# Optimization experiments

Measured on AMD Instinct MI355X. Metric: run time of the kernel, lower is better.

The kernel has to match this reference:

```python
import math
import jax, jax.numpy as jnp
from jax import lax
import numpy as np

D_MODEL = 1024
BATCH = 8
SEQ = 2048
DEPTH = 2

GRID_W = 64
CTX_LEN = 256
HEAD_DIM = 64
ROPE_FREQS_PER_AXIS = HEAD_DIM // 4
ROPE_BASE = 10000.0
EPS = 1e-6
FNET_GROUPS = 8
FNET_GROUP_DIM = 64
FNET_WIDTH = FNET_GROUPS * FNET_GROUP_DIM
RET_HEADS = 4
RET_QK_DIM = HEAD_DIM
RET_V_DIM = 2 * HEAD_DIM
RET_CHUNK = 128
DIFF_HEADS = 4
DIFF_QK_DIM = HEAD_DIM
DIFF_V_DIM = 2 * HEAD_DIM
Q_BLOCK = 128
N_BRANCHES = 3
N_EXPERTS = 16
EC_FACTOR = 2
EXPERT_HIDDEN = 2 * D_MODEL
N_MOD = 6
IN_WIDTHS = (FNET_WIDTH,
             RET_HEADS * RET_QK_DIM, RET_HEADS * RET_QK_DIM, RET_HEADS * RET_V_DIM, RET_HEADS * RET_V_DIM,
             DIFF_HEADS * 2 * DIFF_QK_DIM, DIFF_HEADS * 2 * DIFF_QK_DIM, DIFF_HEADS * DIFF_V_DIM,
             N_BRANCHES * D_MODEL)
IN_WIDTH = sum(IN_WIDTHS)
IN_SPLITS = tuple(int(s) for s in np.cumsum(IN_WIDTHS)[:-1])


def rms_norm(x, gain=None):
    xf = x.astype(jnp.float32)
    y = xf * lax.rsqrt(jnp.mean(xf * xf, axis=-1, keepdims=True) + EPS)
    if gain is not None:
        y = y * gain.astype(jnp.float32)
    return y.astype(x.dtype)


def head_layer_norm(o):
    mu = jnp.mean(o, axis=-1, keepdims=True)
    var = jnp.mean(jnp.square(o - mu), axis=-1, keepdims=True)
    return (o - mu) * lax.rsqrt(var + EPS)


def modulation(cvec, w_mod, b_mod):
    m = jax.nn.silu(cvec) @ w_mod + b_mod
    return jnp.split(m[..., None, :], N_MOD, axis=-1)


def adaln(h, shift, scale):
    return h * (1.0 + scale) + shift


def axial_rope(rows):
    row = jnp.repeat(jnp.arange(rows, dtype=jnp.float32), GRID_W)
    col = jnp.tile(jnp.arange(GRID_W, dtype=jnp.float32), rows)
    inv = ROPE_BASE ** (-jnp.arange(ROPE_FREQS_PER_AXIS, dtype=jnp.float32) / ROPE_FREQS_PER_AXIS)
    ang = jnp.concatenate([row[:, None] * inv, col[:, None] * inv], axis=-1)
    return jnp.cos(ang), jnp.sin(ang)


def apply_rope(x, cos, sin):
    shape = (cos.shape[0],) + (1,) * (x.ndim - 3) + (cos.shape[-1],)
    c = cos.reshape(shape).astype(x.dtype)
    s = sin.reshape(shape).astype(x.dtype)
    x1, x2 = jnp.split(x, 2, axis=-1)
    return jnp.concatenate([x1 * c - x2 * s, x2 * c + x1 * s], axis=-1)


def mixer_inputs(h, w_in, q_gain, k_gain, rope):
    B, N, _ = h.shape
    fo, rq, rk, rv, rg, dq, dk, dv, gates = jnp.split(h @ w_in, IN_SPLITS, axis=-1)
    rq = rq.reshape(B, N, RET_HEADS, RET_QK_DIM) * (RET_QK_DIM ** -0.5)
    rk = rk.reshape(B, N, RET_HEADS, RET_QK_DIM)
    rv = rv.reshape(B, N, RET_HEADS, RET_V_DIM)
    dq = rms_norm(dq.reshape(B, N, DIFF_HEADS, 2, DIFF_QK_DIM), q_gain)
    dk = rms_norm(dk.reshape(B, N, DIFF_HEADS, 2, DIFF_QK_DIM), k_gain)
    dv = dv.reshape(B, N, DIFF_HEADS, DIFF_V_DIM)
    if rope is not None:
        cos, sin = rope
        rq, rk = apply_rope(rq, cos, sin), apply_rope(rk, cos, sin)
        dq, dk = apply_rope(dq, cos, sin), apply_rope(dk, cos, sin)
    return fo, (rq, rk, rv, rg), (dq, dk, dv), gates


def fourier_mix(u):
    B, N, _ = u.shape
    g = u.reshape(B, N, FNET_GROUPS, FNET_GROUP_DIM).astype(jnp.float32)
    f = jnp.fft.fft2(g, axes=(1, 3), norm='ortho').real
    return f.reshape(B, N, FNET_WIDTH).astype(u.dtype)


def retention_scan(q, k, v, log_gamma, state0, include_diag):
    B, N, H, _ = q.shape
    dv = v.shape[-1]
    n_chunks = N // RET_CHUNK

    def to_chunks(t):
        return t.astype(jnp.float32).reshape(B, n_chunks, RET_CHUNK, H, t.shape[-1]).transpose(1, 0, 3, 2, 4)

    qc, kc, vc = to_chunks(q), to_chunks(k), to_chunks(v)
    lg = log_gamma.astype(jnp.float32)
    pos = jnp.arange(RET_CHUNK, dtype=jnp.float32)
    rel = pos[:, None] - pos[None, :]
    keep = (rel >= 0) if include_diag else (rel > 0)
    intra_decay = jnp.where(keep, jnp.exp(lg[:, None, None] * jnp.maximum(rel, 0.0)), 0.0)
    q_decay = jnp.exp(lg[:, None] * (pos + 1.0))[..., None]
    k_decay = jnp.exp(lg[:, None] * (RET_CHUNK - 1.0 - pos))[..., None]
    chunk_decay = jnp.exp(lg * RET_CHUNK)[:, None, None]

    def step(state, blk):
        qb, kb, vb = blk
        scores = jnp.einsum('bhid,bhjd->bhij', qb, kb) * intra_decay
        out = (jnp.einsum('bhij,bhje->bhie', scores, vb)
               + jnp.einsum('bhid,bhde->bhie', qb * q_decay, state))
        state = state * chunk_decay + jnp.einsum('bhjd,bhje->bhde', kb * k_decay, vb)
        return state, out

    state, out = lax.scan(step, state0.astype(jnp.float32), (qc, kc, vc))
    return out.transpose(1, 0, 3, 2, 4).reshape(B, N, H, dv), state


def bidirectional_retention(q, k, v, decays, state_f, state_b):
    out_f, s_f = retention_scan(q, k, v, decays[0], state_f, True)
    out_b, s_b = retention_scan(q[:, ::-1], k[:, ::-1], v[:, ::-1], decays[1], state_b, False)
    return out_f + out_b[:, ::-1], s_f, s_b


def retention_final_states(k, v, decays):
    N = k.shape[1]
    pos = jnp.arange(N, dtype=jnp.float32)
    lg = decays.astype(jnp.float32)
    w_f = jnp.exp(lg[0][None, :] * (N - 1.0 - pos)[:, None])
    w_b = jnp.exp(lg[1][None, :] * pos[:, None])
    kf, vf = k.astype(jnp.float32), v.astype(jnp.float32)
    s_f = jnp.einsum('nh,bnhd,bnhe->bhde', w_f, kf, vf)
    s_b = jnp.einsum('nh,bnhd,bnhe->bhde', w_b, kf, vf)
    return s_f, s_b


def retention_output(o, rg):
    B, N = o.shape[:2]
    return head_layer_norm(o).reshape(B, N, -1).astype(rg.dtype) * jax.nn.silu(rg)


def diff_attention_block(q, k, v, lam):
    s = jnp.einsum('bqhcd,bkhcd->bhcqk', q, k).astype(jnp.float32) * (DIFF_QK_DIM ** -0.5)
    p = jax.nn.softmax(s, axis=-1)
    a = p[:, :, 0] - lam * p[:, :, 1]
    return jnp.einsum('bhqk,bkhe->bqhe', a.astype(v.dtype), v)


def blockwise_diff_attention(q, k, v, lam):
    B, N = q.shape[:2]
    nq = N // Q_BLOCK
    qb = jnp.moveaxis(q.reshape((B, nq, Q_BLOCK) + q.shape[2:]), 1, 0)
    out = lax.map(lambda blk: diff_attention_block(blk, k, v, lam), qb)
    return jnp.moveaxis(out, 0, 1).reshape(B, N, DIFF_HEADS, DIFF_V_DIM)


def diff_output(o, lam_init):
    B, N = o.shape[:2]
    return (rms_norm(o) * (1.0 - lam_init)).reshape(B, N, -1)


def merge_branches(fo, ro, do, gate_logits, w_fo, w_ro, w_do, w_o):
    g_f, g_r, g_d = jnp.split(jax.nn.sigmoid(gate_logits), N_BRANCHES, axis=-1)
    return (g_f * (fo @ w_fo) + g_r * (ro @ w_ro) + g_d * (do @ w_do)) @ w_o


def expert_choice_moe(h, w_router, w_gate, w_up, w_down):
    B, N, D = h.shape
    cap = EC_FACTOR * N // N_EXPERTS
    aff = jax.nn.softmax((h @ w_router).astype(jnp.float32), axis=-1)
    top_w, top_idx = lax.top_k(jnp.swapaxes(aff, 1, 2), cap)
    xs = jax.vmap(lambda hb, ib: hb[ib])(h, top_idx)
    hid = jax.nn.silu(jnp.einsum('becd,edf->becf', xs, w_gate)) * jnp.einsum('becd,edf->becf', xs, w_up)
    ye = jnp.einsum('becf,efd->becd', hid, w_down) * top_w[..., None].astype(h.dtype)
    return jax.vmap(lambda ib, yb: jnp.zeros((N, D), yb.dtype).at[ib.reshape(-1)].add(yb.reshape(-1, D)))(top_idx, ye)


def setup_inputs(seed: int = 0) -> dict:
    key = jax.random.key(seed)
    ks = jax.random.split(key, 24)

    def normal(k, shape, scale):
        return jax.random.normal(k, shape, jnp.float32) * scale

    base_decay = jnp.asarray(np.log(1.0 - 2.0 ** (-5.0 - np.arange(RET_HEADS))), jnp.float32)
    mix_width = FNET_WIDTH
    return {
        'x': normal(ks[0], (BATCH, SEQ, D_MODEL), 1.0),
        'c': normal(ks[1], (BATCH, D_MODEL), 1.0),
        'ctx': normal(ks[2], (BATCH, CTX_LEN, D_MODEL), 1.0),
        'c_ctx': normal(ks[3], (D_MODEL,), 1.0),
        'w_mod': normal(ks[4], (DEPTH, D_MODEL, N_MOD * D_MODEL), 0.5 * D_MODEL ** -0.5),
        'b_mod': normal(ks[5], (DEPTH, N_MOD * D_MODEL), 0.02),
        'g_attn': 1.0 + normal(ks[6], (DEPTH, D_MODEL), 0.02),
        'g_ffn': 1.0 + normal(ks[7], (DEPTH, D_MODEL), 0.02),
        'w_in': normal(ks[8], (DEPTH, D_MODEL, IN_WIDTH), D_MODEL ** -0.5),
        'ret_decay': base_decay * (1.0 + normal(ks[9], (DEPTH, 2, RET_HEADS), 0.05)),
        'diff_qn': 1.0 + normal(ks[10], (DEPTH, DIFF_QK_DIM), 0.02),
        'diff_kn': 1.0 + normal(ks[11], (DEPTH, DIFF_QK_DIM), 0.02),
        'diff_lambda': normal(ks[12], (DEPTH, 4, DIFF_QK_DIM), 0.1),
        'w_fnet_o': normal(ks[13], (DEPTH, mix_width, D_MODEL), mix_width ** -0.5),
        'w_ret_o': normal(ks[14], (DEPTH, RET_HEADS * RET_V_DIM, D_MODEL), (RET_HEADS * RET_V_DIM) ** -0.5),
        'w_diff_o': normal(ks[15], (DEPTH, DIFF_HEADS * DIFF_V_DIM, D_MODEL), (DIFF_HEADS * DIFF_V_DIM) ** -0.5),
        'w_out': normal(ks[16], (DEPTH, D_MODEL, D_MODEL), D_MODEL ** -0.5),
        'w_router': normal(ks[17], (DEPTH, D_MODEL, N_EXPERTS), D_MODEL ** -0.5),
        'w_exp_gate': normal(ks[18], (DEPTH, N_EXPERTS, D_MODEL, EXPERT_HIDDEN), D_MODEL ** -0.5),
        'w_exp_up': normal(ks[19], (DEPTH, N_EXPERTS, D_MODEL, EXPERT_HIDDEN), D_MODEL ** -0.5),
        'w_exp_down': normal(ks[20], (DEPTH, N_EXPERTS, EXPERT_HIDDEN, D_MODEL), EXPERT_HIDDEN ** -0.5),
    }


def reference(x, c, ctx, c_ctx, w_mod, b_mod, g_attn, g_ffn, w_in, ret_decay, diff_qn, diff_kn, diff_lambda,
              w_fnet_o, w_ret_o, w_diff_o, w_out, w_router, w_exp_gate, w_exp_up, w_exp_down):
    B, N, _ = x.shape
    ROWS = N // GRID_W
    rope = axial_rope(ROWS)
    xc = ctx
    zero_state = jnp.zeros((B, RET_HEADS, RET_QK_DIM, RET_V_DIM), jnp.float32)
    for layer in range(DEPTH):
        last = layer == DEPTH - 1
        lam_init = 0.8 - 0.6 * math.exp(-0.3 * layer)
        lq1, lk1, lq2, lk2 = diff_lambda[layer].astype(jnp.float32)
        lam = jnp.exp(jnp.sum(lq1 * lk1)) - jnp.exp(jnp.sum(lq2 * lk2)) + lam_init
        mx = modulation(c, w_mod[layer], b_mod[layer])
        mc = modulation(c_ctx, w_mod[layer], b_mod[layer])
        decays = ret_decay[layer]
        branch_w = (w_fnet_o[layer], w_ret_o[layer], w_diff_o[layer], w_out[layer])
        moe_w = (w_router[layer], w_exp_gate[layer], w_exp_up[layer], w_exp_down[layer])

        hc = adaln(rms_norm(xc, g_attn[layer]), mc[0], mc[1])
        fc, (rqc, rkc, rvc, rgc), (dqc, dkc, dvc), gates_c = mixer_inputs(hc, w_in[layer], diff_qn[layer], diff_kn[layer], None)
        if last:
            s_f, s_b = retention_final_states(rkc, rvc, decays)
        else:
            ro_c, s_f, s_b = bidirectional_retention(rqc, rkc, rvc, decays, zero_state, zero_state)
            do_c = diff_attention_block(dqc, dkc, dvc, lam)
            mix_c = merge_branches(fourier_mix(fc), retention_output(ro_c, rgc), diff_output(do_c, lam_init), gates_c, *branch_w)
            xc_next = xc + mc[2] * mix_c
            h2c = adaln(rms_norm(xc_next, g_ffn[layer]), mc[3], mc[4])
            xc_next = xc_next + mc[5] * expert_choice_moe(h2c, *moe_w)

        h = adaln(rms_norm(x, g_attn[layer]), mx[0], mx[1])
# ... rest of the reference not shown
```

## Files before the change

### kernel.hip

```cpp
#include <hip/hip_runtime.h>
#include <cstdio>
#include <cstdint>

#ifndef PROBE_MASK
#define PROBE_MASK 0
#endif
#ifndef MK_MULTI_LAUNCH
#define MK_MULTI_LAUNCH 0
#endif

#define GAS __attribute__((address_space(1)))
#define LAS __attribute__((address_space(3)))
typedef unsigned short bf16;
typedef short bf16x8 __attribute__((ext_vector_type(8)));
typedef short s16x4 __attribute__((ext_vector_type(4)));
typedef float f32x4 __attribute__((ext_vector_type(4)));
typedef float f32x16 __attribute__((ext_vector_type(16)));
typedef unsigned u32x4 __attribute__((ext_vector_type(4)));
typedef unsigned u32x2 __attribute__((ext_vector_type(2)));
typedef float f32x2_t __attribute__((ext_vector_type(2)));
typedef __bf16 bf16x2_t __attribute__((ext_vector_type(2)));

constexpr int D = 1024, NB = 8, SEQ = 2048, CTX = 256, DEPTH = 2, GRIDW = 64;
constexpr int TC = NB * CTX, TL = NB * SEQ, TA = TC + TL;
// ... 346 lines not shown
        __syncthreads();
    }
    {
        int base = 0;
        for (int layer = 0; layer < DEPTH; ++layer) {
            transpose_matrix(F, inp(F, IN_WIN) + (size_t)layer * D * INW, INW, 512, D, NPROJ, (bf16*)(F.ws + WS_WIN + layer * WIN_L), MapId{0}, base);
            transpose_matrix(F, inp(F, IN_WFO) + (size_t)layer * 512 * D, D, 0, 512, D, (bf16*)(F.ws + WS_WFO + (layer * 3 + 0) * WMG_ONE), MapId{0}, base);
            transpose_matrix(F, inp(F, IN_WRO) + (size_t)layer * 512 * D, D, 0, 512, D, (bf16*)(F.ws + WS_WFO + (layer * 3 + 1) * WMG_ONE), MapId{0}, base);
            transpose_matrix(F, inp(F, IN_WDO) + (size_t)layer * 512 * D, D, 0, 512, D, (bf16*)(F.ws + WS_WFO + (layer * 3 + 2) * WMG_ONE), MapId{0}, base);
            transpose_matrix(F, inp(F, IN_WOUT) + (size_t)layer * D * D, D, 0, D, D, (bf16*)(F.ws + WS_WOUT + layer * WOUT_L), MapId{0}, base);
        }
    }
    convert_expert_weights(F, 0);
}

__device__ __forceinline__ void phase_norm(Frame& F, int layer) {
    const int gw = F.vcu * 8 + F.wave, NGW = F.G * 8, lane = F.lane;
    const bool fin = layer == DEPTH; const int r_lo = (layer >= DEPTH - 1) ? (fin ? TC : 0) : 0;
    float* XR = (float*)(F.ws + WS_XR); const int* INV = (const int*)(F.ws + WS_INV); const bf16* YE = (const bf16*)(F.ws + WS_YE); bf16* HB = (bf16*)(F.ws + WS_HB);
    for (int r = r_lo + gw; r < TA; r += NGW) {
        const int v = vec_of_row(r);
        f32x4 x[4];
        if (layer == 0) { const float* src = r < TC ? inp(F, IN_CTX) + (size_t)r * D : inp(F, IN_X) + (size_t)(r - TC) * D;
#pragma unroll
            for (int j = 0; j < 4; ++j) x[j] = *(const f32x4*)(src + 4 * lane + 256 * j);
        } else {
            const float* src = XR + (size_t)r * D;
#pragma unroll
            for (int j = 0; j < 4; ++j) x[j] = *(const f32x4*)(src + 4 * lane + 256 * j);
            if (!(layer == DEPTH - 1 + 1 && false)) {
                const bool has_moe = !(layer == 1 && r < TC && false);
                if (has_moe) {
                    f32x4 s[4];
#pragma unroll
                    for (int j = 0; j < 4; ++j) s[j] = (f32x4){0.f, 0.f, 0.f, 0.f};
                    const int* inv = INV + (size_t)r * 16;
                    for (int e = 0; e < NE; ++e) { const int slot = __builtin_amdgcn_readfirstlane(inv[e]);
                        if (slot >= 0) { const bf16* y = YE + (size_t)slot * D;
#pragma unroll
                            for (int j = 0; j < 4; ++j) { const u32x2 w = *(const u32x2*)(y + 4 * lane + 256 * j); s[j] += (f32x4){bflo(w.x), bfhi(w.x), bflo(w.y), bfhi(w.y)}; } } }
                    const float* m5 = mod_ptr(F, layer - 1, v, 5);
#pragma unroll
                    for (int j = 0; j < 4; ++j) x[j] += *(const f32x4*)(m5 + 4 * lane + 256 * j) * s[j];
                }
            }
        }
        if (fin) {
#pragma unroll
            for (int j = 0; j < 4; ++j) *(f32x4*)(F.out + (size_t)(r - TC) * D + 4 * lane + 256 * j) = x[j];
            continue;
        }
        if (layer > 0) {
#pragma unroll
            for (int j = 0; j < 4; ++j) *(f32x4*)(XR + (size_t)r * D + 4 * lane + 256 * j) = x[j];
        }
        float ss = 0.f;
#pragma unroll
        for (int j = 0; j < 4; ++j) ss += (x[j].x * x[j].x + x[j].y * x[j].y) + (x[j].z * x[j].z + x[j].w * x[j].w);
        const float rinv = __builtin_amdgcn_rsqf(wave_sum(ss) * (1.0f / D) + EPS);
        const float* g = inp(F, IN_GATTN) + (size_t)layer * D; const float* sh = mod_ptr(F, layer, v, 0); const float* scl = mod_ptr(F, layer, v, 1);
#pragma unroll
        for (int j = 0; j < 4; ++j) { const int k = 4 * lane + 256 * j; const f32x4 gv = *(const f32x4*)(g + k), sv = *(const f32x4*)(sh + k), cv = *(const f32x4*)(scl + k);
            const f32x4 y = (x[j] * rinv * gv) * (cv + 1.0f) + sv;
            u32x2 w; w.x = pk2(y.x, y.y); w.y = pk2(y.z, y.w); *(u32x2*)(HB + (size_t)r * D + k) = w; }
    }
}

using pg8::Unit; using pg8::Acc;
struct SchedGrid {
    int nM, nN, G, c; const char* A; const char* B; size_t a_tile, b_tile; int pm_per_group; size_t b_group;
    __device__ __forceinline__ bool next(int i, Unit& u) const {
        int pm, pn; if (c < 0 || !pg8::grid_order((long)i * G + c, nM, nN, pm, pn)) return false;
        u.pm = pm; u.pn = pn; u.tag = 0; u.A = A + (size_t)pm * a_tile; u.B = B + (size_t)pn * b_tile + (pm_per_group ? (size_t)(pm / pm_per_group) * b_group : 0); return true; }
};
struct SchedMerge {
    int nM, nN, G, c; const char* A; const char* B; size_t a_seg, b_seg, a_tile, b_tile;
    __device__ __forceinline__ bool next(int i, Unit& u) const {
        const int t = i / 3, seg = i - 3 * t; int pm, pn; if (!pg8::grid_order((long)t * G + c, nM, nN, pm, pn)) return false;
        u.pm = pm; u.pn = pn; u.tag = seg; u.A = A + (size_t)seg * a_seg + (size_t)pm * a_tile; u.B = B + (size_t)seg * b_seg + (size_t)pn * b_tile; return true; }
};

struct EpiBf16 {
    static constexpr bool PERM = true;
    bf16* C; int ldc;
    __device__ __forceinline__ void operator()(Acc& acc, const Unit& u, int wr, int wc, int fr, int fq) const {
        const int row0 = u.pm * 256 + wr * 64 + fr, col0 = u.pn * 256 + wc * 32 + 8 * fq;
#pragma unroll
        for (int ai = 0; ai < 2; ++ai)
#pragma unroll
            for (int m = 0; m < 4; ++m) { bf16* rowp = C + (size_t)(row0 + ai * 128 + m * 16) * ldc + col0;
#pragma unroll
                for (int bj = 0; bj < 2; ++bj) { const f32x4 v0 = acc[ai][bj][m][0], v1 = acc[ai][bj][m][1];
                    u32x4 w; w.x = pk2(v0[0], v0[1]); w.y = pk2(v0[2], v0[3]); w.z = pk2(v1[0], v1[1]); w.w = pk2(v1[2], v1[3]);
                    *(u32x4*)(rowp + bj * 128) = w; } }
        pg8::zero_acc(acc);
    }
};
struct EpiGT {
    static constexpr bool PERM = true;
    bf16* GT; bf16* GTC;
    __device__ __forceinline__ void operator()(Acc& acc, const Unit& u, int wr, int wc, int fr, int fq) const {
        const int tok0 = u.pn * 256;
        bf16* base; int pitch, nseq, n0;
        if (tok0 < TC) { const int b = tok0 / CTX; base = GTC + (size_t)b * 512 * 512; pitch = 512; nseq = CTX; n0 = tok0 - b * CTX; }
        else { const int t = tok0 - TC, b = t / SEQ; base = GT + (size_t)b * 512 * 4096; pitch = 4096; nseq = SEQ; n0 = t - b * SEQ; }
        const int crow0 = u.pm * 256 + wr * 64 + fr, ccol0 = wc * 32 + 8 * fq;
#pragma unroll
        for (int ai = 0; ai < 2; ++ai)
#pragma unroll
            for (int m = 0; m < 4; ++m) { const int c = crow0 + ai * 128 + m * 16, part = c >> 9, ch = c & 511;
                bf16* rowp = base + (size_t)ch * pitch + part * nseq + n0 + ccol0;
#pragma unroll
                for (int bj = 0; bj < 2; ++bj) { const f32x4 v0 = acc[ai][bj][m][0], v1 = acc[ai][bj][m][1];
                    u32x4 w; w.x = pk2(v0[0], v0[1]); w.y = pk2(v0[2], v0[3]); w.z = pk2(v1[0], v1[1]); w.w = pk2(v1[2], v1[3]);
                    *(u32x4*)(rowp + bj * 128) = w; } }
        pg8::zero_acc(acc);
    }
};
struct EpiDFT {
    static constexpr bool PERM = true;
    bf16* FO; int nseq; int row_base0;
    __device__ __forceinline__ void operator()(Acc& acc, const Unit& u, int wr, int wc, int fr, int fq) const {
        const int k0 = u.pm * 256 + wr * 64 + fr, b = (u.pn * 256) >> 9, ch0 = ((u.pn * 256) & 511) + wc * 32 + 8 * fq;
        bf16* base = FO + (size_t)(row_base0 + b * nseq + k0) * 512 + ch0;
#pragma unroll
        for (int ai = 0; ai < 2; ++ai)
#pragma unroll
            for (int m = 0; m < 4; ++m) { bf16* rowp = base + (size_t)(ai * 128 + m * 16) * 512;
#pragma unroll
                for (int bj = 0; bj < 2; ++bj) { const f32x4 v0 = acc[ai][bj][m][0], v1 = acc[ai][bj][m][1];
                    u32x4 w; w.x = pk2(v0[0], v0[1]); w.y = pk2(v0[2], v0[3]); w.z = pk2(v1[0], v1[1]); w.w = pk2(v1[2], v1[3]);
                    *(u32x4*)(rowp + bj * 128) = w; } }
        pg8::zero_acc(acc);
    }
};
struct EpiMerge {
    static constexpr bool PERM = true;
    const bf16* PROJ; bf16* MIXB; int row_off;
    __device__ __forceinline__ void operator()(Acc& acc, const Unit& u, int wr, int wc, int fr, int fq) const {
        const int row0 = row_off + u.pm * 256 + wr * 64 + fr, col0 = u.pn * 256 + wc * 32 + 8 * fq, seg = u.tag;
#pragma unroll
        for (int ai = 0; ai < 2; ++ai)
#pragma unroll
            for (int m = 0; m < 4; ++m) { const size_t row = (size_t)(row0 + ai * 128 + m * 16);
#pragma unroll
                for (int bj = 0; bj < 2; ++bj) { const int col = col0 + bj * 128;
                    const u32x4 ga = *(const u32x4*)(PROJ + row * NPROJ + C_GATE + seg * 1024 + col);
                    float f[8];
                    if (seg < 2) { const u32x4 gb = *(const u32x4*)(PROJ + row * NPROJ + C_GATE + (seg + 1) * 1024 + col);
#pragma unroll
                        for (int q = 0; q < 4; ++q) { const float a0 = bflo(ga[q]), a1 = bfhi(ga[q]), b0 = bflo(gb[q]), b1 = bfhi(gb[q]);
                            f[2 * q] = (1.0f + __builtin_amdgcn_exp2f(-b0 * LOG2E)) * __builtin_amdgcn_rcpf(1.0f + __builtin_amdgcn_exp2f(-a0 * LOG2E));
                            f[2 * q + 1] = (1.0f + __builtin_amdgcn_exp2f(-b1 * LOG2E)) * __builtin_amdgcn_rcpf(1.0f + __builtin_amdgcn_exp2f(-a1 * LOG2E)); }
                    } else {
#pragma unroll
                        for (int q = 0; q < 4; ++q) { f[2 * q] = sigmoidf_(bflo(ga[q])); f[2 * q + 1] = sigmoidf_(bfhi(ga[q])); }
                    }
                    f32x4 v0 = acc[ai][bj][m][0], v1 = acc[ai][bj][m][1];
                    v0 = v0 * (f32x4){f[0], f[1], f[2], f[3]}; v1 = v1 * (f32x4){f[4], f[5], f[6], f[7]};
                    if (seg < 2) { acc[ai][bj][m][0] = v0; acc[ai][bj][m][1] = v1; }
                    else { u32x4 w; w.x = pk2(v0[0], v0[1]); w.y = pk2(v0[2], v0[3]); w.z = pk2(v1[0], v1[1]); w.w = pk2(v1[2], v1[3]);
                        *(u32x4*)(MIXB + row * D + col) = w; acc[ai][bj][m][0] = (f32x4){0.f, 0.f, 0.f, 0.f}; acc[ai][bj][m][1] = (f32x4){0.f, 0.f, 0.f, 0.f}; } }
                asm volatile("" ::: "memory"); }
    }
};
struct EpiOut {
    static constexpr bool PERM = false;
    const float* base_ctx; const float* base_lat; float* XR; const float* mod2; int row_off;
    __device__ __forceinline__ void operator()(Acc& acc, const Unit& u, int wr, int wc, int fr, int fq) const {
        const int row0 = row_off + u.pm * 256 + wr * 64 + fr, col0 = u.pn * 256 + wc * 32 + 4 * fq;
        const int v = vec_of_row(row_off + u.pm * 256);
        f32x4 mv[2][2];
#pragma unroll
        for (int bj = 0; bj < 2; ++bj)
#pragma unroll
            for (int n = 0; n < 2; ++n) mv[bj][n] = *(const f32x4*)(mod2 + (size_t)v * 6144 + col0 + bj * 128 + n * 16);
#pragma unroll
        for (int ai = 0; ai < 2; ++ai)
#pragma unroll
            for (int m = 0; m < 4; ++m) { const int row = row0 + ai * 128 + m * 16;
                const float* bp = row < TC ? base_ctx + (size_t)row * D : base_lat + (size_t)(row - TC) * D; float* op = XR + (size_t)row * D;
#pragma unroll
                for (int bj = 0; bj < 2; ++bj)
#pragma unroll
                    for (int n = 0; n < 2; ++n) { const int c = col0 + bj * 128 + n * 16; *(f32x4*)(op + c) = *(const f32x4*)(bp + c) + mv[bj][n] * acc[ai][bj][m][n]; } }
        pg8::zero_acc(acc);
    }
};
struct EpiGU {
    static constexpr bool PERM = true;
    bf16* HID;
    __device__ __forceinline__ void operator()(Acc& acc, const Unit& u, int wr, int wc, int fr, int fq) const {
        const int row0 = u.pm * 256 + wr * 64 + fr, col0 = u.pn * 128 + wc * 32 + 8 * fq;
#pragma unroll
        for (int ai = 0; ai < 2; ++ai)
#pragma unroll
            for (int m = 0; m < 4; ++m) { float h[8];
#pragma unroll
                for (int n = 0; n < 2; ++n)
#pragma unroll
                    for (int j = 0; j < 4; ++j) { const float g = acc[ai][0][m][n][j], up = acc[ai][1][m][n][j]; h[4 * n + j] = siluf_(g) * up; }
                u32x4 w; w.x = pk2(h[0], h[1]); w.y = pk2(h[2], h[3]); w.z = pk2(h[4], h[5]); w.w = pk2(h[6], h[7]);
                *(u32x4*)(HID + (size_t)(row0 + ai * 128 + m * 16) * EH + col0) = w; }
        pg8::zero_acc(acc);
    }
};
struct EpiDown {
    static constexpr bool PERM = true;
    bf16* YE; const float* topw;
    __device__ __forceinline__ void operator()(Acc& acc, const Unit& u, int wr, int wc, int fr, int fq) const {
        const int row0 = u.pm * 256 + wr * 64 + fr, col0 = u.pn * 256 + wc * 32 + 8 * fq;
#pragma unroll
        for (int ai = 0; ai < 2; ++ai)
#pragma unroll
            for (int m = 0; m < 4; ++m) { const int row = row0 + ai * 128 + m * 16; const float tw = topw[row];
#pragma unroll
                for (int bj = 0; bj < 2; ++bj) { const f32x4 v0 = acc[ai][bj][m][0] * tw, v1 = acc[ai][bj][m][1] * tw;
                    u32x4 w; w.x = pk2(v0[0], v0[1]); w.y = pk2(v0[2], v0[3]); w.z = pk2(v1[0], v1[1]); w.w = pk2(v1[2], v1[3]);
                    *(u32x4*)(YE + (size_t)row * D + col0 + bj * 128) = w; } }
        pg8::zero_acc(acc);
    }
};

__device__ __forceinline__ void phase_inproj(Frame& F, int layer) {
    const char* HB = (const char*)(F.ws + WS_HB); const char* WT = (const char*)(F.ws + WS_WIN + layer * WIN_L);
    {
        SchedGrid S{TA / 256, NPROJ / 256, F.G, (int)blockIdx.x, HB, WT, (size_t)256 * D * 2, (size_t)256 * D * 2, 0, 0};
        EpiBf16 E{(bf16*)(F.ws + WS_PROJ), NPROJ};
        pg8::gemm_phase(F.lds, F.tid, D, S, E);
    }
    {
        SchedGrid S{4, TA / 256, F.G, (int)blockIdx.x, WT + (size_t)6144 * D * 2, HB, (size_t)256 * D * 2, (size_t)256 * D * 2, 0, 0};
        EpiGT E{(bf16*)(F.ws + WS_GT), (bf16*)(F.ws + WS_GTC)};
        pg8::gemm_phase(F.lds, F.tid, D, S, E);
    }
}

__device__ __forceinline__ void phase_rope(Frame& F, int layer) {
    const int gw = F.vcu * 8 + F.wave, NGW = F.G * 8, lane = F.lane, s = lane & 15, vq = lane >> 4;
    bf16* PROJ = (bf16*)(F.ws + WS_PROJ); const float* rc = (const float*)(F.ws + WS_ROPE); const float* rs = rc + SEQ * 32;
    const float qg0 = inp(F, IN_QN)[layer * 64 + 2 * s], qg1 = inp(F, IN_QN)[layer * 64 + 2 * s + 1], qg2 = inp(F, IN_QN)[layer * 64 + 32 + 2 * s], qg3 = inp(F, IN_QN)[layer * 64 + 33 + 2 * s];
    const float kg0 = inp(F, IN_KN)[layer * 64 + 2 * s], kg1 = inp(F, IN_KN)[layer * 64 + 2 * s + 1], kg2 = inp(F, IN_KN)[layer * 64 + 32 + 2 * s], kg3 = inp(F, IN_KN)[layer * 64 + 33 + 2 * s];
    for (int r = gw; r < TA; r += NGW) {
        const bool lat = r >= TC; const int pos = lat ? (r - TC) % SEQ : 0;
        float c0 = 1.f, c1 = 1.f, s0 = 0.f, s1 = 0.f;
        if (lat) { c0 = rc[pos * 32 + 2 * s]; c1 = rc[pos * 32 + 2 * s + 1]; s0 = rs[pos * 32 + 2 * s]; s1 = rs[pos * 32 + 2 * s + 1]; }
#pragma unroll
        for (int pass = 0; pass < 6; ++pass) {
            const int vi = pass * 4 + vq;
            const int col = vi < 4 ? C_RQ + vi * 64 : vi < 8 ? C_RK + (vi - 4) * 64 : vi < 16 ? C_DQ + (vi - 8) * 64 : C_DK + (vi - 16) * 64;
            bf16* p = PROJ + (size_t)r * NPROJ + col;
            const unsigned wa = *(const unsigned*)(p + 2 * s), wb = *(const unsigned*)(p + 32 + 2 * s);
            float a0 = bflo(wa), a1 = bfhi(wa), b0 = bflo(wb), b1 = bfhi(wb);
            if (vi >= 8) {
                float ss = a0 * a0 + a1 * a1 + b0 * b0 + b1 * b1;
                ss += __shfl_xor(ss, 1); ss += __shfl_xor(ss, 2); ss += __shfl_xor(ss, 4); ss += __shfl_xor(ss, 8);
                const float rinv = __builtin_amdgcn_rsqf(ss * (1.0f / 64.0f) + EPS);
                if (vi < 16) { a0 *= rinv * qg0; a1 *= rinv * qg1; b0 *= rinv * qg2; b1 *= rinv * qg3; }
                else { a0 *= rinv * kg0; a1 *= rinv * kg1; b0 *= rinv * kg2; b1 *= rinv * kg3; }
            } else if (vi < 4) { a0 *= 0.125f; a1 *= 0.125f; b0 *= 0.125f; b1 *= 0.125f; }
            float o0 = a0 * c0 - b0 * s0, o1 = a1 * c1 - b1 * s1, o2 = b0 * c0 + a0 * s0, o3 = b1 * c1 + a1 * s1;
            if (vi >= 8 && vi < 16) { const float k = 0.125f * LOG2E; o0 *= k; o1 *= k; o2 *= k; o3 *= k; }
            *(unsigned*)(p + 2 * s) = pk2(o0, o1); *(unsigned*)(p + 32 + 2 * s) = pk2(o2, o3);
        }
    }
}

namespace att {
constexpr int KPITCH = 144, VPITCH = 320, KC_BYTES = 64 * KPITCH, V_BYTES = 64 * VPITCH, BUF_BYTES = 2 * KC_BYTES + V_BYTES;
constexpr int SCR_OFF = 2 * BUF_BYTES;
constexpr int QW_OFF = SCR_OFF + 8 * 256;
__device__ __forceinline__ int crow(int r, int hi) { return (r & 3) + 8 * (r >> 2) + 4 * hi; }
__device__ __forceinline__ s16x4 vtr(const LAS unsigned char* p) { typedef short v4i16_t __attribute__((ext_vector_type(4))); return __builtin_bit_cast(s16x4, __builtin_amdgcn_ds_read_tr16_b64_v4i16((LAS v4i16_t*)p)); }

struct UnitDesc {
    int mode;
    int qrow0;
    int qpos0;
    int h;
    int krowA, ntA;
    int krowB, ntB;
    int kindB;
    int nseq;
    int outrow0;
    float lgf, lgb;
    float lam, scale_out;
};

__device__ __forceinline__ void unit(const Frame& F, const UnitDesc& u) {
    LAS unsigned char* lds = F.lds;
    const int tid = F.tid, lane = F.lane, wid = F.wave, r32 = lane & 31, hi = lane >> 5;
    const bf16* PROJ = (const bf16*)(F.ws + WS_PROJ);
    const bool diff = u.mode == 0;
    const int comp = diff ? (wid >> 2) : 0;
    const int qoff = diff ? 32 * (wid & 3) : 32 * wid;
    const int kcol = diff ? C_DK + u.h * 128 : C_RK + u.h * 64, vcol = diff ? C_DV + u.h * 128 : C_RV + u.h * 128;
    const int qcol = diff ? C_DQ + u.h * 128 + comp * 64 : C_RQ + u.h * 64;
    const int NT = u.ntA + u.ntB;
    bf16x8 qf[4];
    { const bf16* qp = PROJ + (size_t)(u.qrow0 + qoff + r32) * NPROJ + qcol + 8 * hi;
#pragma unroll
      for (int s = 0; s < 4; ++s) qf[s] = *(const bf16x8*)(qp + 16 * s); }
    f32x16 o[4];
#pragma unroll
    for (int d = 0; d < 4; ++d) o[d] = (f32x16){};
    float lsum = 0.f;
    u32x4 kreg[2], vreg[2];
    auto tile_row = [&](int t) { return t < u.ntA ? u.krowA + 64 * t : u.krowB + 64 * (t - u.ntA); };
    auto load_tile = [&](int t) {
        const int row0 = tile_row(t);
#pragma unroll
// ... 141 lines not shown
    const bool solo = F.G <= NDFT_CU;
    (void)solo;
    for (;;) {
        if (F.tid == 0) *qw = __hip_atomic_fetch_add(qctr, 1u, RLX_AGENT);
        __syncthreads();
        const int i = (int)*qw;
        __syncthreads();
        if (i >= nunits) break;
        att::UnitDesc u{};
        u.lam = lam; u.scale_out = so;
        if (i < 512) { const int b = i >> 6, h = (i >> 4) & 3, qb = i & 15; u.mode = 0; u.h = h; u.qrow0 = TC + b * SEQ + qb * 128; u.qpos0 = qb * 128; u.krowA = TC + b * SEQ; u.ntA = 32; u.krowB = b * CTX; u.ntB = 4; }
        else if (i < 768) { const int j = i - 512, b = j >> 5, h = (j >> 3) & 3, qb = j & 7; u.mode = 1; u.h = h; u.qrow0 = TC + b * SEQ + qb * 256; u.qpos0 = qb * 256; u.krowA = TC + b * SEQ; u.ntA = 32; u.krowB = b * CTX; u.ntB = 4; u.kindB = 1; u.nseq = SEQ; }
        else if (i < 832) { const int j = i - 768, b = j >> 3, h = (j >> 1) & 3, qb = j & 1; u.mode = 0; u.h = h; u.qrow0 = b * CTX + qb * 128; u.qpos0 = qb * 128; u.krowA = b * CTX; u.ntA = 4; u.krowB = 0; u.ntB = 0; }
        else { const int j = i - 832, b = j >> 2, h = j & 3; u.mode = 1; u.h = h; u.qrow0 = b * CTX; u.qpos0 = 0; u.krowA = b * CTX; u.ntA = 4; u.krowB = 0; u.ntB = 0; u.kindB = 0; u.nseq = CTX; }
        u.outrow0 = u.qrow0;
        if (u.mode == 1) { u.lgf = inp(F, IN_RDEC)[(layer * 2 + 0) * 4 + u.h] * LOG2E; u.lgb = inp(F, IN_RDEC)[(layer * 2 + 1) * 4 + u.h] * LOG2E; }
        att::unit(F, u);
    }
}

__device__ __forceinline__ void phase_merge(Frame& F, int layer) {
    const int row_off = layer == DEPTH - 1 ? TC : 0, M = TA - row_off;
    SchedMerge S{M / 256, D / 256, F.G, (int)blockIdx.x, (const char*)(F.ws + WS_FO) + (size_t)row_off * 512 * 2, (const char*)(F.ws + WS_WFO + (size_t)layer * 3 * WMG_ONE), MIX_ONE, WMG_ONE, (size_t)256 * 512 * 2, (size_t)256 * 512 * 2};
    EpiMerge E{(const bf16*)(F.ws + WS_PROJ), (bf16*)(F.ws + WS_MIXB), row_off};
    pg8::gemm_phase(F.lds, F.tid, 512, S, E);
}
__device__ __forceinline__ void phase_outproj(Frame& F, int layer) {
    const int row_off = layer == DEPTH - 1 ? TC : 0, M = TA - row_off;
    SchedGrid S{M / 256, D / 256, F.G, (int)blockIdx.x, (const char*)(F.ws + WS_MIXB) + (size_t)row_off * D * 2, (const char*)(F.ws + WS_WOUT + layer * WOUT_L), (size_t)256 * D * 2, (size_t)256 * D * 2, 0, 0};
    const float* XR = (const float*)(F.ws + WS_XR);
    EpiOut E{layer == 0 ? inp(F, IN_CTX) : XR, layer == 0 ? inp(F, IN_X) : XR + (size_t)TC * D, (float*)(F.ws + WS_XR), (const float*)(F.ws + WS_MOD) + (size_t)layer * 9 * 6144 + 2 * 1024, row_off};
    pg8::gemm_phase(F.lds, F.tid, D, S, E);
}

__device__ __forceinline__ void phase_norm2(Frame& F, int layer) {
    const int gw = F.vcu * 8 + F.wave, NGW = F.G * 8, lane = F.lane, tid = F.tid;
    LAS float* wr_t = (LAS float*)F.lds;
    const float* wrt = inp(F, IN_WROUTER) + (size_t)layer * D * NE;
    for (int i = tid; i < D * NE; i += 512) { const int k = i >> 4, e = i & 15; wr_t[e * 1024 + k] = wrt[i]; }
    __syncthreads();
    const int r_lo = layer == DEPTH - 1 ? TC : 0;
    const float* XR = (const float*)(F.ws + WS_XR); bf16* HB = (bf16*)(F.ws + WS_HB); float* AFF = (float*)(F.ws + WS_AFF);
    for (int r = r_lo + gw; r < TA; r += NGW) {
        const int v = vec_of_row(r);
        f32x4 x[4];
#pragma unroll
        for (int j = 0; j < 4; ++j) x[j] = *(const f32x4*)(XR + (size_t)r * D + 4 * lane + 256 * j);
        float ss = 0.f;
#pragma unroll
        for (int j = 0; j < 4; ++j) ss += (x[j].x * x[j].x + x[j].y * x[j].y) + (x[j].z * x[j].z + x[j].w * x[j].w);
        const float rinv = __builtin_amdgcn_rsqf(wave_sum(ss) * (1.0f / D) + EPS);
        const float* g = inp(F, IN_GFFN) + (size_t)layer * D; const float* sh = mod_ptr(F, layer, v, 3); const float* scl = mod_ptr(F, layer, v, 4);
#pragma unroll
        for (int j = 0; j < 4; ++j) { const int k = 4 * lane + 256 * j; const f32x4 gv = *(const f32x4*)(g + k), sv = *(const f32x4*)(sh + k), cv = *(const f32x4*)(scl + k);
            x[j] = (x[j] * rinv * gv) * (cv + 1.0f) + sv;
            u32x2 w; w.x = pk2(x[j].x, x[j].y); w.y = pk2(x[j].z, x[j].w); *(u32x2*)(HB + (size_t)r * D + k) = w; }
        float mine = 0.f;
#pragma unroll
        for (int eg = 0; eg < 4; ++eg) {
            float a[4];
#pragma unroll
            for (int q = 0; q < 4; ++q) { float t = 0.f;
#pragma unroll
                for (int j = 0; j < 4; ++j) { const f32x4 w = *(const LAS f32x4*)(wr_t + (4 * eg + q) * 1024 + 4 * lane + 256 * j); t += (x[j].x * w.x + x[j].y * w.y) + (x[j].z * w.z + x[j].w * w.w); }
                a[q] = t; }
#pragma unroll
            for (int o = 1; o < 64; o <<= 1) {
#pragma unroll
                for (int q = 0; q < 4; ++q) a[q] += __shfl_xor(a[q], o); }
#pragma unroll
            for (int q = 0; q < 4; ++q) mine = (lane == 4 * eg + q) ? a[q] : mine;
            asm volatile("" ::: "memory");
        }
        float mx = mine;
        mx = fmaxf(mx, __shfl_xor(mx, 1)); mx = fmaxf(mx, __shfl_xor(mx, 2)); mx = fmaxf(mx, __shfl_xor(mx, 4)); mx = fmaxf(mx, __shfl_xor(mx, 8));
        const float ex = __expf(mine - mx); float den = ex;
        den += __shfl_xor(den, 1); den += __shfl_xor(den, 2); den += __shfl_xor(den, 4); den += __shfl_xor(den, 8);
        if (lane < 16) AFF[(size_t)r * 16 + lane] = ex * __builtin_amdgcn_rcpf(den);
    }
    __syncthreads();
}

__device__ __forceinline__ void phase_topk(Frame& F, int layer) {
    const bool last = layer == DEPTH - 1; const int tid = F.tid, lane = F.lane;
    const int RPE = last ? 2048 : 2304, lat_off = last ? 0 : 256;
    LAS float* vals = (LAS float*)F.lds;
    LAS int* sel = (LAS int*)(F.lds + 8192);
    const float* AFF = (const float*)(F.ws + WS_AFF); int* INV = (int*)(F.ws + WS_INV); float* TOPW = (float*)(F.ws + WS_TOPW);
    const bf16* HB = (const bf16*)(F.ws + WS_HB); bf16* XS = (bf16*)(F.ws + WS_XS);
    const int nitems = last ? 256 : 384;
    for (int item = F.vcu; item < nitems; item += F.G) {
        int n, C, tokrow0, e, slot0, el0, nel;
        if (item < 256) { const int be = item >> 1, half = item & 1, b = be >> 4; e = be & 15; n = SEQ; C = 256; tokrow0 = TC + b * SEQ; slot0 = e * RPE + lat_off + b * 256; el0 = half * 1024; nel = 1024; }
        else { const int be = item - 256, b = be >> 4; e = be & 15; n = CTX; C = 32; tokrow0 = b * CTX; slot0 = e * RPE + b * 32; el0 = 0; nel = 256; }
        for (int k = tid; k < n; k += 512) vals[k] = AFF[(size_t)(tokrow0 + k) * 16 + e];
        __syncthreads();
        const int i0 = el0 + tid, i1 = i0 + 512; const bool act0 = tid < nel, act1 = (tid + 512) < nel;
        const float v0 = act0 ? vals[i0] : 0.f, v1 = act1 ? vals[i1] : 0.f;
        int c0 = 0, c1 = 0;
        for (int j4 = 0; j4 < n / 4; ++j4) { const f32x4 a = *(const LAS f32x4*)(vals + 4 * j4);
#pragma unroll
            for (int q = 0; q < 4; ++q) { const int j = 4 * j4 + q; const float aj = a[q];
                c0 += (aj > v0 || (aj == v0 && j < i0)) ? 1 : 0; c1 += (aj > v1 || (aj == v1 && j < i1)) ? 1 : 0; } }
        if (act0) { const int R = c0 < C ? slot0 + c0 : -1; sel[tid] = R; INV[(size_t)(tokrow0 + i0) * 16 + e] = R; if (R >= 0) TOPW[R] = v0; }
        if (act1) { const int R = c1 < C ? slot0 + c1 : -1; sel[tid + 512] = R; INV[(size_t)(tokrow0 + i1) * 16 + e] = R; if (R >= 0) TOPW[R] = v1; }
        __syncthreads();
        for (int li = F.wave; li < nel; li += 8) { const int R = sel[li];
            if (R >= 0) { const u32x4* src = (const u32x4*)(HB + (size_t)(tokrow0 + el0 + li) * D); u32x4* dst = (u32x4*)(XS + (size_t)R * D);
                const u32x4 a = src[lane], bq = src[lane + 64]; dst[lane] = a; dst[lane + 64] = bq; } }
        __syncthreads();
    }
}

__device__ __forceinline__ void phase_gateup(Frame& F, int layer) {
    const int RPE = layer == DEPTH - 1 ? 2048 : 2304;
    SchedGrid S{NE * RPE / 256, 4096 / 256, F.G, (int)blockIdx.x, (const char*)(F.ws + WS_XS), (const char*)(F.ws + WS_WGU), (size_t)256 * D * 2, (size_t)256 * D * 2, RPE / 256, WGU_E};
    EpiGU E{(bf16*)(F.ws + WS_HID)};
    pg8::gemm_phase(F.lds, F.tid, D, S, E);
}
__device__ __forceinline__ void phase_down(Frame& F, int layer) {
    const int RPE = layer == DEPTH - 1 ? 2048 : 2304;
    SchedGrid S{NE * RPE / 256, D / 256, F.G, (int)blockIdx.x, (const char*)(F.ws + WS_HID), (const char*)(F.ws + WS_WD), (size_t)256 * EH * 2, (size_t)256 * EH * 2, RPE / 256, WD_E};
    EpiDown E{(bf16*)(F.ws + WS_YE), (const float*)(F.ws + WS_TOPW)};
    pg8::gemm_phase(F.lds, F.tid, EH, S, E);
}

constexpr int NPHASE = 1 + 10 * DEPTH + 1;
__global__ void __launch_bounds__(512, 2) mk_fwd(Args args) {
    extern __shared__ __attribute__((aligned(16))) unsigned char lds_raw[];
    Frame F;
    F.lds = (LAS unsigned char*)lds_raw; F.MISC = (volatile LAS unsigned*)(F.lds + MISC_OFF);
    F.tid = threadIdx.x; F.lane = F.tid & 63; F.wave = __builtin_amdgcn_readfirstlane(F.tid >> 6);
    F.G = gridDim.x; { const int bx = blockIdx.x; F.vcu = (F.G % 8 == 0) ? (bx % 8) * (F.G / 8) + bx / 8 : bx; }
    F.ws = args.ws; F.ctl = (unsigned*)(args.ws + WS_CTL); F.out = args.out;
    for (int u = F.tid; u < (LDS_BYTES - LDSCTL_OFF) / 4; u += 512) ((LAS unsigned*)(F.lds + LDSCTL_OFF))[u] = 0u;
    __syncthreads();
    XcdBarrier bar; bar.bar = F.ctl + CW_BAR; bar.x = 0; bar.st = nullptr;
    const bool multi = (args.ph_hi - args.ph_lo) > 1;
    if (multi) bar = xcd_barrier_post(F.ctl + CW_BAR, F.MISC + 8);
    for (int ph = args.ph_lo; ph < args.ph_hi; ++ph) {
        const int layer = (ph - 1) / 10, k = (ph == 0) ? 10 : (ph == NPHASE - 1) ? 12 : (ph - 1) % 10;
        int reps = 1 + ((PROBE_MASK >> k) & 1);
        if (k == 0 && layer > 0 && (PROBE_MASK & 2048)) reps = 2;
        for (int rep = 0; rep < reps; ++rep) {
            { unsigned long long w = (unsigned long long)args.ws; asm volatile("" : "+s"(w)); F.ws = (unsigned char*)w; F.ctl = (unsigned*)(F.ws + WS_CTL); }
            { unsigned long long kp = (unsigned long long)__builtin_amdgcn_kernarg_segment_ptr(); asm volatile("" : "+s"(kp)); F.karg = (const void __attribute__((address_space(4)))*)kp; }
            { int l = (int)__builtin_amdgcn_mbcnt_hi(~0u, __builtin_amdgcn_mbcnt_lo(~0u, 0u)); asm volatile("" : "+v"(l)); F.lane = l; F.tid = F.wave * 64 + l; }
#ifdef ONLY_PHASE
            if (k != ONLY_PHASE) continue;
#endif
            switch (k) {
                case 10: phase_prologue(F); break;
                case 12: phase_norm(F, DEPTH); break;
                case 0: if (rep == 0) phase_norm(F, layer); if (layer > 0) convert_expert_weights(F, layer); break;
                case 1: phase_inproj(F, layer); break;
                case 2: if (rep == 0) phase_rope(F, layer); break;
                case 3: phase_mixers(F, layer, rep); break;
                case 4: phase_merge(F, layer); break;
                case 5: if (rep == 0) phase_outproj(F, layer); break;
                case 6: phase_norm2(F, layer); break;
                case 7: phase_topk(F, layer); break;
                case 8: phase_gateup(F, layer); break;
                default: phase_down(F, layer); break;
            }
            if (rep + 1 < reps || ph + 1 < args.ph_hi) xcd_barrier(bar);
        }
    }
}

extern "C" void kernel_launch(void* const* d_in, const int* in_sizes, int n_in, void* d_out, int out_size, void* d_ws, size_t ws_size, hipStream_t stream) {
    static int grid = 0;
    if (grid == 0) {
        if (n_in != 21 || out_size != TL * D || ws_size < WS_END) { fprintf(stderr, "kernel_launch: unexpected shapes (n_in %d, out %d, ws %zu need %zu)\n", n_in, out_size, ws_size, (size_t)WS_END); grid = -1; return; }
        int dev = 0, cus = 0, per_cu = 0;
        if (hipGetDevice(&dev) != hipSuccess || hipDeviceGetAttribute(&cus, hipDeviceAttributeMultiprocessorCount, dev) != hipSuccess) { grid = -1; return; }
        if (hipFuncSetAttribute((const void*)mk_fwd, hipFuncAttributeMaxDynamicSharedMemorySize, LDS_BYTES) != hipSuccess) { fprintf(stderr, "kernel_launch: hipFuncSetAttribute failed\n"); grid = -1; return; }
        if (hipOccupancyMaxActiveBlocksPerMultiprocessor(&per_cu, (const void*)mk_fwd, 512, LDS_BYTES) != hipSuccess || per_cu < 1) { fprintf(stderr, "kernel_launch: occupancy query says %d\n", per_cu); per_cu = 1; }
        (void)hipGetLastError();
        grid = cus * (per_cu >= 1 ? 1 : 1);
        if (grid % 8 != 0 || grid <= NDFT_CU) fprintf(stderr, "kernel_launch: unusual grid %d\n", grid);
    }
    if (grid < 0) return;
    (void)hipMemsetAsync((char*)d_ws + WS_CTL, 0, CTL_BYTES, stream);
    Args a{};
    for (int i = 0; i < 21; ++i) a.in[i] = (const float*)d_in[i];
    a.out = (float*)d_out; a.ws = (unsigned char*)d_ws;
#if MK_MULTI_LAUNCH
    for (int ph = 0; ph < NPHASE; ++ph) { a.ph_lo = ph; a.ph_hi = ph + 1; hipLaunchKernelGGL(mk_fwd, dim3(grid), dim3(512), LDS_BYTES, stream, a); }
#else
    a.ph_lo = 0; a.ph_hi = NPHASE;
    void* kargs[] = {&a};
    hipError_t e = hipLaunchCooperativeKernel((const void*)mk_fwd, dim3(grid), dim3(512), kargs, LDS_BYTES, stream);
// ... 4 lines not shown
```

Baseline: 3.592 ms.

## Apply gate sigmoids in in-projection epilogue and replace rank-count top-k with radix select

```diff
diff --git a/kernel.hip b/kernel.hip
--- a/kernel.hip
+++ b/kernel.hip
@@ -452,15 +452,19 @@
 
 struct EpiBf16 {
     static constexpr bool PERM = true;
-    bf16* C; int ldc;
+    bf16* C; int ldc; int sig_pn0;
     __device__ __forceinline__ void operator()(Acc& acc, const Unit& u, int wr, int wc, int fr, int fq) const {
         const int row0 = u.pm * 256 + wr * 64 + fr, col0 = u.pn * 256 + wc * 32 + 8 * fq;
+        const bool sig = u.pn >= sig_pn0;
 #pragma unroll
         for (int ai = 0; ai < 2; ++ai)
 #pragma unroll
             for (int m = 0; m < 4; ++m) { bf16* rowp = C + (size_t)(row0 + ai * 128 + m * 16) * ldc + col0;
 #pragma unroll
-                for (int bj = 0; bj < 2; ++bj) { const f32x4 v0 = acc[ai][bj][m][0], v1 = acc[ai][bj][m][1];
+                for (int bj = 0; bj < 2; ++bj) { f32x4 v0 = acc[ai][bj][m][0], v1 = acc[ai][bj][m][1];
+                    if (sig) {
+#pragma unroll
+                        for (int j = 0; j < 4; ++j) { v0[j] = sigmoidf_(v0[j]); v1[j] = sigmoidf_(v1[j]); } }
                     u32x4 w; w.x = pk2(v0[0], v0[1]); w.y = pk2(v0[2], v0[3]); w.z = pk2(v1[0], v1[1]); w.w = pk2(v1[2], v1[3]);
                     *(u32x4*)(rowp + bj * 128) = w; } }
         pg8::zero_acc(acc);
@@ -519,12 +523,10 @@
                     float f[8];
                     if (seg < 2) { const u32x4 gb = *(const u32x4*)(PROJ + row * NPROJ + C_GATE + (seg + 1) * 1024 + col);
 #pragma unroll
-                        for (int q = 0; q < 4; ++q) { const float a0 = bflo(ga[q]), a1 = bfhi(ga[q]), b0 = bflo(gb[q]), b1 = bfhi(gb[q]);
-                            f[2 * q] = (1.0f + __builtin_amdgcn_exp2f(-b0 * LOG2E)) * __builtin_amdgcn_rcpf(1.0f + __builtin_amdgcn_exp2f(-a0 * LOG2E));
-                            f[2 * q + 1] = (1.0f + __builtin_amdgcn_exp2f(-b1 * LOG2E)) * __builtin_amdgcn_rcpf(1.0f + __builtin_amdgcn_exp2f(-a1 * LOG2E)); }
+                        for (int q = 0; q < 4; ++q) { f[2 * q] = bflo(ga[q]) * __builtin_amdgcn_rcpf(bflo(gb[q])); f[2 * q + 1] = bfhi(ga[q]) * __builtin_amdgcn_rcpf(bfhi(gb[q])); }
                     } else {
 #pragma unroll
-                        for (int q = 0; q < 4; ++q) { f[2 * q] = sigmoidf_(bflo(ga[q])); f[2 * q + 1] = sigmoidf_(bfhi(ga[q])); }
+                        for (int q = 0; q < 4; ++q) { f[2 * q] = bflo(ga[q]); f[2 * q + 1] = bfhi(ga[q]); }
                     }
                     f32x4 v0 = acc[ai][bj][m][0], v1 = acc[ai][bj][m][1];
                     v0 = v0 * (f32x4){f[0], f[1], f[2], f[3]}; v1 = v1 * (f32x4){f[4], f[5], f[6], f[7]};
@@ -596,7 +598,7 @@
     const char* HB = (const char*)(F.ws + WS_HB); const char* WT = (const char*)(F.ws + WS_WIN + layer * WIN_L);
     {
         SchedGrid S{TA / 256, NPROJ / 256, F.G, (int)blockIdx.x, HB, WT, (size_t)256 * D * 2, (size_t)256 * D * 2, 0, 0};
-        EpiBf16 E{(bf16*)(F.ws + WS_PROJ), NPROJ};
+        EpiBf16 E{(bf16*)(F.ws + WS_PROJ), NPROJ, C_GATE / 256};
         pg8::gemm_phase(F.lds, F.tid, D, S, E);
     }
     {
@@ -904,32 +906,62 @@
 }
 
 __device__ __forceinline__ void phase_topk(Frame& F, int layer) {
-    const bool last = layer == DEPTH - 1; const int tid = F.tid, lane = F.lane;
+    const bool last = layer == DEPTH - 1; const int tid = F.tid, lane = F.lane, wave = F.wave;
     const int RPE = last ? 2048 : 2304, lat_off = last ? 0 : 256;
-    LAS float* vals = (LAS float*)F.lds;
-    LAS int* sel = (LAS int*)(F.lds + 8192);
+    LAS unsigned* part = (LAS unsigned*)F.lds;
+    LAS unsigned* cntG = part + 16;
+    LAS unsigned* cntE = cntG + 32;
+    LAS int* lst = (LAS int*)(cntE + 32);
     const float* AFF = (const float*)(F.ws + WS_AFF); int* INV = (int*)(F.ws + WS_INV); float* TOPW = (float*)(F.ws + WS_TOPW);
     const bf16* HB = (const bf16*)(F.ws + WS_HB); bf16* XS = (bf16*)(F.ws + WS_XS);
-    const int nitems = last ? 256 : 384;
+    const int nitems = last ? 128 : 256;
     for (int item = F.vcu; item < nitems; item += F.G) {
-        int n, C, tokrow0, e, slot0, el0, nel;
-        if (item < 256) { const int be = item >> 1, half = item & 1, b = be >> 4; e = be & 15; n = SEQ; C = 256; tokrow0 = TC + b * SEQ; slot0 = e * RPE + lat_off + b * 256; el0 = half * 1024; nel = 1024; }
-        else { const int be = item - 256, b = be >> 4; e = be & 15; n = CTX; C = 32; tokrow0 = b * CTX; slot0 = e * RPE + b * 32; el0 = 0; nel = 256; }
-        for (int k = tid; k < n; k += 512) vals[k] = AFF[(size_t)(tokrow0 + k) * 16 + e];
+        int n, C, tokrow0, e, slot0;
+        if (item < 128) { const int b = item >> 4; e = item & 15; n = SEQ; C = 256; tokrow0 = TC + b * SEQ; slot0 = e * RPE + lat_off + b * 256; }
+        else { const int be = item - 128, b = be >> 4; e = be & 15; n = CTX; C = 32; tokrow0 = b * CTX; slot0 = e * RPE + b * 32; }
+        float v[4]; unsigned key[4];
+#pragma unroll
+        for (int q = 0; q < 4; ++q) { const int i = tid + 512 * q; v[q] = i < n ? AFF[(size_t)(tokrow0 + i) * 16 + e] : 0.f; key[q] = __builtin_bit_cast(unsigned, v[q]); }
+        unsigned t = 0u;
+        for (int bit = 30; bit >= 0; --bit) {
+            const unsigned cand = t | (1u << bit); unsigned c = 0u;
+#pragma unroll
+            for (int q = 0; q < 4; ++q) c += (unsigned)__builtin_popcountll(__ballot(key[q] >= cand));
+            if (lane == 0) part[(bit & 1) * 8 + wave] = c;
+            __syncthreads();
+            unsigned tot = 0u;
+#pragma unroll
+            for (int w = 0; w < 8; ++w) tot += part[(bit & 1) * 8 + w];
+            if (tot >= (unsigned)C) t = cand;
+        }
+        unsigned long long bg[4], be_[4];
+#pragma unroll
+        for (int q = 0; q < 4; ++q) { bg[q] = __ballot(key[q] > t); be_[q] = __ballot(key[q] == t && key[q] != 0u);
+            if (lane == 0) { cntG[q * 8 + wave] = (unsigned)__builtin_popcountll(bg[q]); cntE[q * 8 + wave] = (unsigned)__builtin_popcountll(be_[q]); } }
         __syncthreads();
-        const int i0 = el0 + tid, i1 = i0 + 512; const bool act0 = tid < nel, act1 = (tid + 512) < nel;
-        const float v0 = act0 ? vals[i0] : 0.f, v1 = act1 ? vals[i1] : 0.f;
-        int c0 = 0, c1 = 0;
-        for (int j4 = 0; j4 < n / 4; ++j4) { const f32x4 a = *(const LAS f32x4*)(vals + 4 * j4);
-#pragma unroll
-            for (int q = 0; q < 4; ++q) { const int j = 4 * j4 + q; const float aj = a[q];
-                c0 += (aj > v0 || (aj == v0 && j < i0)) ? 1 : 0; c1 += (aj > v1 || (aj == v1 && j < i1)) ? 1 : 0; } }
-        if (act0) { const int R = c0 < C ? slot0 + c0 : -1; sel[tid] = R; INV[(size_t)(tokrow0 + i0) * 16 + e] = R; if (R >= 0) TOPW[R] = v0; }
-        if (act1) { const int R = c1 < C ? slot0 + c1 : -1; sel[tid + 512] = R; INV[(size_t)(tokrow0 + i1) * 16 + e] = R; if (R >= 0) TOPW[R] = v1; }
+        unsigned totG = 0u, baseG[4] = {0u, 0u, 0u, 0u}, baseE[4] = {0u, 0u, 0u, 0u}; unsigned runG = 0u, runE = 0u;
+#pragma unroll
+        for (int q = 0; q < 4; ++q)
+#pragma unroll
+            for (int w = 0; w < 8; ++w) { const unsigned g = cntG[q * 8 + w], ee = cntE[q * 8 + w]; if (w == wave) { baseG[q] = runG; baseE[q] = runE; } runG += g; runE += ee; }
+        totG = runG;
+        const unsigned need = (unsigned)C - totG;
+        const unsigned long long lt = (1ull << lane) - 1ull;
+#pragma unroll
+        for (int q = 0; q < 4; ++q) { const int i = tid + 512 * q;
+            if (i < n) {
+                const bool g = (bg[q] >> lane) & 1ull, eq = (be_[q] >> lane) & 1ull;
+                const unsigned myG = baseG[q] + (unsigned)__builtin_popcountll(bg[q] & lt), myE = baseE[q] + (unsigned)__builtin_popcountll(be_[q] & lt);
+                int sl = -1;
+                if (g) sl = (int)myG; else if (eq && myE < need) sl = (int)(totG + myE);
+                const int R = sl >= 0 ? slot0 + sl : -1;
+                INV[(size_t)(tokrow0 + i) * 16 + e] = R;
+                if (sl >= 0) { TOPW[R] = v[q]; lst[sl] = i; }
+            } }
         __syncthreads();
-        for (int li = F.wave; li < nel; li += 8) { const int R = sel[li];
-            if (R >= 0) { const u32x4* src = (const u32x4*)(HB + (size_t)(tokrow0 + el0 + li) * D); u32x4* dst = (u32x4*)(XS + (size_t)R * D);
-                const u32x4 a = src[lane], bq = src[lane + 64]; dst[lane] = a; dst[lane + 64] = bq; } }
+        for (int sidx = wave; sidx < C; sidx += 8) { const int i = lst[sidx];
+            const u32x4* src = (const u32x4*)(HB + (size_t)(tokrow0 + i) * D); u32x4* dst = (u32x4*)(XS + (size_t)(slot0 + sidx) * D);
+            const u32x4 a = src[lane], bq = src[lane + 64]; dst[lane] = a; dst[lane + 64] = bq; }
         __syncthreads();
     }
 }
```

Result: faster. 3.404 ms (-5.2%).
